# Performance work log

Measured on AMD Instinct MI355X. Metric: run time of the kernel, lower is better.

Reference implementation:

```python
import math
import jax
import jax.numpy as jnp
from jax import lax
import numpy as np

D_MODEL = 1024
BATCH = 4
SEQ = 4096
DEPTH = 4

GRID_W = 64
CTX_LEN = 256
EPS = 1e-6
N_BRANCH = 3
BRANCH_W = D_MODEL // 2
N_MOD = 9
D_FF = ((8 * D_MODEL // 3 + 255) // 256) * 256
CONV_W = 4
CONV_LEFT = 2
ML_HEADS = 4
ML_DV = BRANCH_W // ML_HEADS
ML_DK = ML_DV // 2
ML_QK = ML_HEADS * ML_DK
ML_V = BRANCH_W
ML_CHUNK = 64
LRU_WIDTH = BRANCH_W
LRU_BLOCKS = 8
LRU_BLOCK = LRU_WIDTH // LRU_BLOCKS
LRU_C = 8.0
DN_HEADS = 4
DN_DV = BRANCH_W // DN_HEADS
DN_DK = DN_DV
DN_K = DN_HEADS * DN_DK
DN_V = BRANCH_W
DN_CHUNK = 64
IN_WIDTHS = (ML_QK, ML_QK, ML_V, ML_V, 4 * ML_HEADS,
             LRU_WIDTH, LRU_WIDTH,
             DN_K, DN_K, DN_V, DN_V, 4 * DN_HEADS,
             N_BRANCH * D_MODEL)
D_IN = sum(IN_WIDTHS)


def rmsnorm(x, g):
    x32 = x.astype(jnp.float32)
    y = x32 * lax.rsqrt(jnp.mean(x32 * x32, axis=-1, keepdims=True) + EPS)
    return (y * g.astype(jnp.float32)).astype(x.dtype)


def l2norm(x):
    x32 = x.astype(jnp.float32)
    return (x32 * lax.rsqrt(jnp.sum(x32 * x32, axis=-1, keepdims=True) + EPS)).astype(x.dtype)


def modulate(x, g, shift, scale):
    return rmsnorm(x, g) * (1 + scale) + shift


def centred_conv(x, w):
    L = x.shape[1]
    xp = jnp.pad(x, ((0, 0), (CONV_LEFT, CONV_W - 1 - CONV_LEFT), (0, 0)))
    return sum(xp[:, j:j + L] * w[j] for j in range(CONV_W))


def to_chunks(a, T):
    B, L = a.shape[:2]
    return jnp.moveaxis(a.reshape((B, L // T, T) + a.shape[2:]), 1, 0)


def from_chunks(a):
    nc, B, T = a.shape[:3]
    return jnp.moveaxis(a, 0, 1).reshape((B, nc * T) + a.shape[3:])


def to_colmajor(a):
    B, S = a.shape[:2]
    rows = S // GRID_W
    a = a.reshape((B, rows, GRID_W) + a.shape[2:])
    return jnp.swapaxes(a, 1, 2).reshape((B, S) + a.shape[3:])


def from_colmajor(a):
    B, S = a.shape[:2]
    rows = S // GRID_W
    a = a.reshape((B, GRID_W, rows) + a.shape[2:])
    return jnp.swapaxes(a, 1, 2).reshape((B, S) + a.shape[3:])


def bidir_prefix(scan_fn, ctx_f, ctx_b, lat_f, lat_b, init):
    flip = lambda t: tuple(jnp.flip(a, axis=1) for a in t)
    st_f, yc_f = scan_fn(ctx_f, init)
    _, yl_f = scan_fn(lat_f, st_f)
    st_b, yc_b = scan_fn(flip(ctx_b), init)
    _, yl_b = scan_fn(flip(lat_b), st_b)
    return yc_f + jnp.flip(yc_b, axis=1), yl_f + jnp.flip(yl_b, axis=1)


def mlstm_scan(inp, state):
    dtype = inp[0].dtype
    q, k, v, ig, fg = (a.astype(jnp.float32) for a in inp)
    T = ML_CHUNK
    causal = jnp.tril(jnp.ones((T, T), dtype=bool))

    def step(carry, blk):
        C, n, m = carry
        qc, kc, vc, ic, fc = blk
        b = jnp.cumsum(jax.nn.log_sigmoid(fc), axis=1)
        logD = b[:, :, None, :] - b[:, None, :, :] + ic[:, None, :, :]
        logD = jnp.where(causal[None, :, :, None], logD, -jnp.inf)
        inter = b + m[:, None, :]
        m_t = jnp.maximum(inter, jnp.max(logD, axis=2))
        w_in = jnp.exp(inter - m_t)
        s = jnp.einsum('bthd,bshd->btsh', qc, kc) * jnp.exp(logD - m_t[:, :, None, :])
        num = jnp.einsum('btsh,bshv->bthv', s, vc) + w_in[..., None] * jnp.einsum('bthd,bhdv->bthv', qc, C)
        den = jnp.sum(s, axis=2) + w_in * jnp.einsum('bthd,bhd->bth', qc, n)
        h = num / jnp.maximum(jnp.abs(den), jnp.exp(-m_t))[..., None]
        bT = b[:, -1]
        log_ws = bT[:, None, :] - b + ic
        m_new = jnp.maximum(bT + m, jnp.max(log_ws, axis=1))
        ws = jnp.exp(log_ws - m_new[:, None, :])
        dec = jnp.exp(bT + m - m_new)
        C = dec[..., None, None] * C + jnp.einsum('bth,bthd,bthv->bhdv', ws, kc, vc)
        n = dec[..., None] * n + jnp.einsum('bth,bthd->bhd', ws, kc)
        return (C, n, m_new), h

    state, h = lax.scan(step, state, tuple(to_chunks(a, T) for a in (q, k, v, ig, fg)))
    return state, from_chunks(h).astype(dtype)


def _mlstm_prep(q, k, v, gt, gate_b):
    B, L, _ = q.shape
    q = q.reshape(B, L, ML_HEADS, ML_DK) * (ML_DK ** -0.5)
    k = k.reshape(B, L, ML_HEADS, ML_DK)
    v = v.reshape(B, L, ML_HEADS, ML_DV)
    gt = gt.reshape(B, L, 4, ML_HEADS) + gate_b
    return (q, k, v, gt[:, :, 0], gt[:, :, 2]), (q, k, v, gt[:, :, 1], gt[:, :, 3])


def _mlstm_out(h, o, norm_g):
    B, L = h.shape[:2]
    h = rmsnorm(h, norm_g.reshape(ML_HEADS, ML_DV)).reshape(B, L, ML_V)
    return h * jax.nn.sigmoid(o)


def mlstm_branch(pc, pl, gate_b, norm_g, with_ctx_out):
    fc, bc = _mlstm_prep(pc[0], pc[1], pc[2], pc[4], gate_b)
    fl, bl = _mlstm_prep(pl[0], pl[1], pl[2], pl[4], gate_b)
    B = pl[0].shape[0]
    init = (jnp.zeros((B, ML_HEADS, ML_DK, ML_DV), jnp.float32),
            jnp.zeros((B, ML_HEADS, ML_DK), jnp.float32),
            jnp.zeros((B, ML_HEADS), jnp.float32))
    hc, hl = bidir_prefix(mlstm_scan, fc, bc, fl, bl, init)
    yc = _mlstm_out(hc, pc[3], norm_g) if with_ctx_out else None
    return yc, _mlstm_out(hl, pl[3], norm_g)


def blockdiag(x, w):
    B, L, C = x.shape
    return jnp.einsum('blni,nij->blnj', x.reshape(B, L, LRU_BLOCKS, LRU_BLOCK), w).reshape(B, L, C)


def lru_scan(inp, h0):
    dtype = inp[1].dtype
    log_a, bx = (a.astype(jnp.float32) for a in inp)
    a = jnp.exp(log_a)
    bx = bx.at[:, 0].add(a[:, 0] * h0)
    comb = lambda l, r: (l[0] * r[0], r[0] * l[1] + r[1])
    _, h = lax.associative_scan(comb, (a, bx), axis=1)
    return h[:, -1], h.astype(dtype)


def _lru_prep(xb, conv_w, conv_b, w_a, b_a, w_x, b_x, lam):
    xc = centred_conv(xb, conv_w) + conv_b

    def direction(d):
        r = jax.nn.sigmoid(blockdiag(xc, w_a[d]) + b_a[d])
        i = jax.nn.sigmoid(blockdiag(xc, w_x[d]) + b_x[d])
        log_a = -LRU_C * jax.nn.softplus(-lam[d]) * r
        return (log_a, jnp.sqrt(-jnp.expm1(2 * log_a)) * (i * xc))

    return direction(0), direction(1)


def lru_branch(pc, pl, conv_w, conv_b, w_a, b_a, w_x, b_x, lam, with_ctx_out):
    fc, bc = _lru_prep(pc[0], conv_w, conv_b, w_a, b_a, w_x, b_x, lam)
    fl, bl = _lru_prep(pl[0], conv_w, conv_b, w_a, b_a, w_x, b_x, lam)
    init = jnp.zeros((pl[0].shape[0], LRU_WIDTH), jnp.float32)
    hc, hl = bidir_prefix(lru_scan, fc, bc, fl, bl, init)
    yc = hc * jax.nn.gelu(pc[1]) if with_ctx_out else None
    return yc, hl * jax.nn.gelu(pl[1])


def gdn_scan(inp, S0):
    dtype = inp[0].dtype
    q, k, v, g, beta = (a.astype(jnp.float32) for a in inp)
    T = DN_CHUNK
    incl = jnp.tril(jnp.ones((T, T), dtype=bool))
    strict = jnp.tril(jnp.ones((T, T), dtype=bool), -1)
    eye = jnp.eye(T, dtype=jnp.float32)

    def step(S, blk):
        qc, kc, vc, gc, bc = blk
        qc, kc, vc = (jnp.swapaxes(a, 1, 2) for a in (qc, kc, vc))
        gc, bc = jnp.swapaxes(gc, 1, 2), jnp.swapaxes(bc, 1, 2)
        G = jnp.cumsum(gc, axis=-1)
        diff = G[..., :, None] - G[..., None, :]
        gam = jnp.where(incl, jnp.exp(jnp.where(incl, diff, 0.0)), 0.0)
        A = jnp.where(strict, bc[..., :, None] * jnp.einsum('bhtd,bhsd->bhts', kc, kc) * gam, 0.0)
        rhs = jnp.concatenate([bc[..., None] * vc, bc[..., None] * kc * jnp.exp(G)[..., None]], axis=-1)
        sol = lax.linalg.triangular_solve(eye + A, rhs, left_side=True, lower=True, unit_diagonal=True)
        u, w = sol[..., :DN_DV], sol[..., DN_DV:]
        vnew = u - jnp.einsum('bhtk,bhkv->bhtv', w, S)
        o = (jnp.exp(G)[..., None] * jnp.einsum('bhtk,bhkv->bhtv', qc, S)
             + jnp.einsum('bhts,bhsv->bhtv', jnp.einsum('bhtk,bhsk->bhts', qc, kc) * gam, vnew))
        GT = G[..., -1]
        S = (jnp.exp(GT)[..., None, None] * S
             + jnp.einsum('bhs,bhsk,bhsv->bhkv', jnp.exp(GT[..., None] - G), kc, vnew))
        return S, jnp.swapaxes(o, 1, 2)

    S, o = lax.scan(step, S0, tuple(to_chunks(a, T) for a in (q, k, v, g, beta)))
    return S, from_chunks(o).astype(dtype)


def _gdn_prep(q, k, v, ba, conv_w, a_log, dt_bias):
    B, L, _ = q.shape
    qkv = jax.nn.silu(centred_conv(jnp.concatenate([q, k, v], axis=-1), conv_w))
    q, k, v = jnp.split(qkv, [DN_K, 2 * DN_K], axis=-1)
    q = l2norm(q.reshape(B, L, DN_HEADS, DN_DK)) * (DN_DK ** -0.5)
    k = l2norm(k.reshape(B, L, DN_HEADS, DN_DK))
    v = v.reshape(B, L, DN_HEADS, DN_DV)
    ba = ba.reshape(B, L, 4, DN_HEADS).astype(jnp.float32)
    beta = jax.nn.sigmoid(ba[:, :, 0:2])
    g = -jnp.exp(a_log.astype(jnp.float32)) * jax.nn.softplus(ba[:, :, 2:4] + dt_bias.astype(jnp.float32))
    return (q, k, v, g[:, :, 0], beta[:, :, 0]), (q, k, v, g[:, :, 1], beta[:, :, 1])


def _gdn_out(o, z, norm_g):
    B, L = o.shape[:2]
    z = z.reshape(B, L, DN_HEADS, DN_DV)
    return (rmsnorm(o, norm_g) * jax.nn.silu(z)).reshape(B, L, DN_V)


def dn_branch(pc, pl, conv_w, a_log, dt_bias, norm_g, with_ctx_out):
    fc, bc = _gdn_prep(pc[0], pc[1], pc[2], pc[4], conv_w, a_log, dt_bias)
    fl, bl = _gdn_prep(to_colmajor(pl[0]), to_colmajor(pl[1]), to_colmajor(pl[2]), to_colmajor(pl[4]),
# ... rest of the reference not shown
```

## Files before the change

### kernel.hip

```cpp
#include <hip/hip_runtime.h>
#include <hip/hip_cooperative_groups.h>
#include <cstdio>
namespace cg = cooperative_groups;

#define LAS __attribute__((address_space(3)))
#define DEVI __device__ __forceinline__
typedef unsigned short bf16_t;
typedef short bf16x8 __attribute__((ext_vector_type(8)));
typedef float f32x4 __attribute__((ext_vector_type(4)));
typedef float f32x2 __attribute__((ext_vector_type(2)));
typedef unsigned u32x4 __attribute__((ext_vector_type(4)));
typedef unsigned u32x2 __attribute__((ext_vector_type(2)));

constexpr int D = 1024, NBATCH = 4, SEQ = 4096, CTXL = 256, DEPTH = 4, DFF = 2816, DINP = 7936;
constexpr int MLAT = NBATCH * SEQ, MTOT = MLAT + NBATCH * CTXL;
constexpr int NCH = 68;
constexpr int C_MLQ = 0, C_MLK = 256, C_MLV = 512, C_MLO = 1024, C_MLG = 1536, C_LRX = 1552, C_LRY = 2064,
              C_DNQ = 2576, C_DNZ = 4112, C_DNBA = 4624, C_GATE = 4640, C_END = 7712;
constexpr float EPS = 1e-6f;

constexpr size_t SZ_WGU = (size_t)2 * DFF * D * 2, SZ_WDN = (size_t)D * DFF * 2;
constexpr size_t WS_MOD = 16384;
constexpr size_t WS_WGU = 1u << 20;
constexpr size_t WS_WDN = WS_WGU + 2 * SZ_WGU;
// ... 476 lines not shown
#pragma unroll
        for (int i = 0; i < 4; ++i) ss += x[i][0] * x[i][0] + x[i][1] * x[i][1] + x[i][2] * x[i][2] + x[i][3] * x[i][3];
        ss = wsum(ss); const float rs = rsqrtf(ss * (1.f / D) + EPS);
#pragma unroll
        for (int i = 0; i < 4; ++i) { const f32x4 h = x[i] * rs * qg[i] * (qs[i] + 1.f) + qa[i]; u32x2 w; w[0] = pk2(h[0], h[1]); w[1] = pk2(h[2], h[3]);
            *(u32x2*)(H + (size_t)row * D + co + 256 * i) = w; }
    }
}

DEVI void gdn_load(const bf16_t* P, const float* convw, int b, int c, int h, int dir, int want, bf16_t* sQ, bf16_t* sK, bf16_t* sKT, bf16_t* sVT, int tid) {
    const bool isctx = c < 4;
#pragma unroll
    for (int r = 0; r < 6; ++r) {
        const int task = tid + 512 * r, seg = r >> 1, rem = task & 1023, t = rem >> 4, cgp = rem & 15;
        if (seg == 0 && !(want & 1)) continue;
        if (seg == 1 && !(want & 6)) continue;
        if (seg == 2 && !(want & 8)) continue;
        int p = (isctx ? c : c - 4) * 64 + t; if (dir) p = (isctx ? 255 : 4095) - p;
        const int ch = seg * 512 + h * 128 + cgp * 8;
        float a[8];
#pragma unroll
        for (int e = 0; e < 8; ++e) a[e] = 0.f;
#pragma unroll
        for (int j = 0; j < 4; ++j) {
            const int row = pos_row(true, b, isctx, p + j - 2);
            if (row >= 0) {
                const u32x4 raw = *(const u32x4*)(P + (size_t)row * DINP + C_DNQ + ch); float x[8]; unpack8(raw, x);
                const f32x4 w0 = *(const f32x4*)(convw + j * 1536 + ch), w1 = *(const f32x4*)(convw + j * 1536 + ch + 4);
                a[0] += w0[0] * x[0]; a[1] += w0[1] * x[1]; a[2] += w0[2] * x[2]; a[3] += w0[3] * x[3];
                a[4] += w1[0] * x[4]; a[5] += w1[1] * x[5]; a[6] += w1[2] * x[6]; a[7] += w1[3] * x[7];
            }
        }
        float ss = 0.f;
#pragma unroll
        for (int e = 0; e < 8; ++e) { a[e] = silu(a[e]); ss += a[e] * a[e]; }
        if (seg < 2) {
            ss += __shfl_xor(ss, 1, 64); ss += __shfl_xor(ss, 2, 64); ss += __shfl_xor(ss, 4, 64); ss += __shfl_xor(ss, 8, 64);
            float inv = rsqrtf(ss + EPS); if (seg == 0) inv *= 0.08838834764831845f;
#pragma unroll
            for (int e = 0; e < 8; ++e) a[e] *= inv;
        }
        if (seg == 0) *(u32x4*)(sQ + t * 136 + cgp * 8) = pack8(a);
        else if (seg == 1) {
            if (want & 2) *(u32x4*)(sK + t * 136 + cgp * 8) = pack8(a);
            if (want & 4) {
#pragma unroll
                for (int e = 0; e < 8; ++e) sKT[tix(cgp * 8 + e, t)] = (bf16_t)f2bf(a[e]); }
        } else {
#pragma unroll
            for (int e = 0; e < 8; ++e) sVT[tix(cgp * 8 + e, t)] = (bf16_t)f2bf(a[e]);
        }
    }
}
DEVI void gdn_gates(const PW& p, const bf16_t* P, int l, int b, int c, int h, int dir, float* sc, int lane) {
    const int row = tok_row(true, dir, b, c, lane);
    const float bb = bf2f(P[(size_t)row * DINP + C_DNBA + dir * 4 + h]), aa = bf2f(P[(size_t)row * DINP + C_DNBA + 8 + dir * 4 + h]);
    const float beta = sigm(bb);
    const float g = -__expf(pin(20)[l * 8 + dir * 4 + h]) * softplus(aa + pin(21)[l * 8 + dir * 4 + h]);
    float G = g;
#pragma unroll
    for (int o = 1; o < 64; o <<= 1) { const float t = __shfl_up(G, o, 64); if (lane >= o) G += t; }
    const float GT = __shfl(G, 63, 64);
    sc[lane] = G; sc[64 + lane] = beta; sc[128 + lane] = __expf(G); sc[192 + lane] = __expf(GT - G); if (lane == 0) sc[256] = __expf(GT);
}

DEVI void gdn_prep_item(const PW& pw0, int l, int item, unsigned char* shm_in, int wv) {
    const PW p{opq64(pw0.ws)};
    unsigned char* shm = opq(shm_in);
    const int tid = MYTID, wid = __builtin_amdgcn_readfirstlane(tid >> 6), lane = tid & 63, fr = lane & 15, fq = lane >> 4;
    const int c = item % NCH, h = (item / NCH) & 3, b = (item / (NCH * 4)) & 3, dir = item / (NCH * 16);
    const bf16_t* P = (const bf16_t*)(p.ws + WS_P);
    bf16_t* sK = (bf16_t*)shm;
    bf16_t* sKT = (bf16_t*)(shm + 17408);
    bf16_t* sVT = (bf16_t*)(shm + 35840);
    float* sTm = (float*)(shm + 54272);
    bf16_t* sT1 = (bf16_t*)(shm + 71680);
    bf16_t* sT2 = (bf16_t*)(shm + 80896);
    bf16_t* sWT = (bf16_t*)(shm + 90112);
    bf16_t* sUT = (bf16_t*)(shm + 108544);
    float* sc = (float*)(shm + 126976);
    if (tid < 257) sc[tid] = ((const float*)(p.ws + WS_GATES))[(size_t)item * 320 + tid];
    gdn_load(P, pin(19) + (size_t)l * 4 * 1536, b, c, h, dir, 2 | 4 | 8, nullptr, sK, sKT, sVT, tid);
    lbar();
#pragma unroll
    for (int ti = 0; ti < 2; ++ti) {
        const int tile = wid * 2 + ti, mt = tile >> 2, nt = tile & 3;
        f32x4 acc = (f32x4){0.f, 0.f, 0.f, 0.f};
#pragma unroll
        for (int kk = 0; kk < 4; ++kk) acc = MFMA16(ldfrag(sK, 136, mt * 16, kk * 32, lane), ldfrag(sK, 136, nt * 16, kk * 32, lane), acc);
        const int s = nt * 16 + fr;
#pragma unroll
        for (int j = 0; j < 4; ++j) { const int t = mt * 16 + fq * 4 + j; sTm[t * 68 + s] = s < t ? sc[64 + t] * acc[j] * __expf(sc[t] - sc[s]) : 0.f; }
    }
    lbar();
    float* tmpY = (float*)sWT;
    if (wid < 4) {
        const int o = wid * 16, c = lane & 15;
        int lz; asm volatile("v_mov_b32 %0, 0" : "=v"(lz));
        const float* tm = sTm + lz;
        float x[16];
#pragma unroll
        for (int t = 0; t < 16; ++t) {
            float v = -sTm[(o + t) * 68 + o + c];
#pragma unroll
            for (int s4 = 0; s4 < (t + 3) / 4; ++s4) {
                const f32x4 a = *(const f32x4*)(tm + (o + t) * 68 + o + s4 * 4);
#pragma unroll
                for (int e = 0; e < 4; ++e) if (s4 * 4 + e < t) v -= a[e] * x[s4 * 4 + e];
            }
            x[t] = v;
        }
        asm volatile("s_waitcnt lgkmcnt(0)" ::: "memory");
        if (lane < 16) {
#pragma unroll
            for (int t = 0; t < 16; ++t) sTm[(o + t) * 68 + o + c] = x[t] + (t == c ? 1.f : 0.f);
        }
    }
    lbar();
    {
        const int blk = tid >> 8, r = (tid >> 4) & 15, c = tid & 15, ib = (blk ? 3 : 1) * 16, jb = ib - 16;
        float y = 0.f;
#pragma unroll
        for (int s2 = 0; s2 < 16; ++s2) y += sTm[(ib + r) * 68 + jb + s2] * sTm[(jb + s2) * 68 + jb + c];
        tmpY[blk * 272 + r * 17 + c] = y;
        lbar();
        float z = 0.f;
#pragma unroll
        for (int s2 = 0; s2 < 16; ++s2) z += sTm[(ib + r) * 68 + ib + s2] * tmpY[blk * 272 + s2 * 17 + c];
        lbar();
        sTm[(ib + r) * 68 + jb + c] = -z;
    }
    lbar();
    {
        float y[2];
#pragma unroll
// ... 6 lines not shown
        lbar();
#pragma unroll
        for (int u = 0; u < 2; ++u) { const int o = tid + 512 * u, r = o >> 5, c = o & 31; float a = 0.f;
#pragma unroll 8
            for (int s2 = 0; s2 < 32; ++s2) a += sTm[(32 + r) * 68 + 32 + s2] * tmpY[s2 * 33 + c];
            y[u] = a; }
#pragma unroll
        for (int u = 0; u < 2; ++u) { const int o = tid + 512 * u, r = o >> 5, c = o & 31; sTm[(32 + r) * 68 + c] = -y[u]; }
    }
    lbar();
#pragma unroll
    for (int u = 0; u < 8; ++u) {
        const int o = tid + 512 * u, t = o >> 6, s2 = o & 63; const float xv = sTm[t * 68 + s2], bt = sc[64 + s2];
        sT1[t * 72 + s2] = (bf16_t)f2bf(xv * bt * sc[128 + s2]); sT2[t * 72 + s2] = (bf16_t)f2bf(xv * bt);
    }
    lbar();
    bf16_t* GW = (bf16_t*)(p.ws + WS_H) + (size_t)item * 64 * 128;
    bf16_t* GU = (bf16_t*)(p.ws + WS_GU) + (size_t)item * 64 * 128;
    {
        const int tid2 = opaque(tid), lane = tid2 & 63, fr = lane & 15, fq = lane >> 4;
        const int mt = wid;
#pragma unroll
        for (int nt = 0; nt < 4; ++nt) {
            f32x4 aw = (f32x4){0.f, 0.f, 0.f, 0.f}, au = aw;
#pragma unroll
            for (int kk = 0; kk < 2; ++kk) { aw = MFMA16(ldfragT(sKT, mt * 16, kk * 32, lane), ldfrag(sT1, 72, nt * 16, kk * 32, lane), aw);
                au = MFMA16(ldfragT(sVT, mt * 16, kk * 32, lane), ldfrag(sT2, 72, nt * 16, kk * 32, lane), au); }
            const int t = nt * 16 + fr, r0 = mt * 16 + fq * 4; const float dec = sc[192 + t];
            u32x2 w; w[0] = pk2(aw[0], aw[1]); w[1] = pk2(aw[2], aw[3]); *(u32x2*)(GW + t * 128 + r0) = w;
            w[0] = pk2(au[0], au[1]); w[1] = pk2(au[2], au[3]); *(u32x2*)(GU + t * 128 + r0) = w;
#pragma unroll
            for (int j = 0; j < 4; ++j) { sWT[tix(r0 + j, t)] = (bf16_t)f2bf(aw[j] * dec); sUT[tix(r0 + j, t)] = (bf16_t)f2bf(au[j] * dec); }
        }
    }
    lbar();
    bf16_t* GB = (bf16_t*)(p.ws + WS_GB) + (size_t)item * 128 * 128;
    bf16_t* GN = (bf16_t*)(p.ws + WS_GN) + (size_t)item * 128 * 128;
    {
        const int tid2 = opaque(tid), lane = tid2 & 63, fr = lane & 15, fq = lane >> 4;
        const int mt = wid;
#pragma unroll
        for (int nt = 0; nt < 8; ++nt) {
            f32x4 ab = (f32x4){0.f, 0.f, 0.f, 0.f}, an = ab;
#pragma unroll
            for (int kk = 0; kk < 2; ++kk) { ab = MFMA16(ldfragT(sWT, mt * 16, kk * 32, lane), ldfragT(sKT, nt * 16, kk * 32, lane), ab);
                an = MFMA16(ldfragT(sKT, mt * 16, kk * 32, lane), ldfragT(sUT, nt * 16, kk * 32, lane), an); }
            const int cc = nt * 16 + fr, r0 = mt * 16 + fq * 4;
            u32x2 w; w[0] = pk2(-ab[0], -ab[1]); w[1] = pk2(-ab[2], -ab[3]); *(u32x2*)(GB + cc * 128 + r0) = w;
            w[0] = pk2(an[0], an[1]); w[1] = pk2(an[2], an[3]); *(u32x2*)(GN + cc * 128 + r0) = w;
        }
    }
    if (tid == 0) ((float*)(p.ws + WS_SM + SM_GDEC))[item] = sc[256];
    lbar();
}

DEVI void gdn_seq_unit(const PW& pw0, int unit, unsigned char* shm_in, int wv) {
    const PW p{opq64(pw0.ws)};
    unsigned char* shm = opq(shm_in);
    const int tid = MYTID, wid = __builtin_amdgcn_readfirstlane(tid >> 6), lane = tid & 63, fr = lane & 15, fq = lane >> 4;
    const int chain = unit >> 3, es = unit & 7;
    bf16_t* sS = (bf16_t*)shm;
    const bf16_t* GB = (const bf16_t*)(p.ws + WS_GB) + (size_t)chain * NCH * 16384;
    bf16_t* GN = (bf16_t*)(p.ws + WS_GN) + (size_t)chain * NCH * 16384;
    const float* GDEC = (const float*)(p.ws + WS_SM + SM_GDEC) + chain * NCH;
    f32x4 acc = (f32x4){0.f, 0.f, 0.f, 0.f};
    constexpr int PF = 4;
    bf16x8 an[PF][4]; u32x2 nn[PF]; float dn[PF];
    const size_t aoff = (size_t)(wid * 16 + fr) * 128 + fq * 8, noff = (size_t)(es * 16 + fr) * 128 + wid * 16 + fq * 4;
#pragma unroll
    for (int u = 0; u < PF; ++u) {
#pragma unroll
        for (int kk = 0; kk < 4; ++kk) an[u][kk] = *(const bf16x8*)(GB + (size_t)u * 16384 + aoff + kk * 32);
        nn[u] = *(const u32x2*)(GN + (size_t)u * 16384 + noff); dn[u] = GDEC[u];
    }
#pragma unroll 1
    for (int c0 = 0; c0 < NCH; c0 += PF) {
#pragma unroll
        for (int u = 0; u < PF; ++u) {
            const int c = c0 + u;
            bf16x8 a[4]; const u32x2 ncur = nn[u]; const float dcur = dn[u];
#pragma unroll
            for (int kk = 0; kk < 4; ++kk) a[kk] = an[u][kk];
            u32x2 sw; sw[0] = pk2(acc[0], acc[1]); sw[1] = pk2(acc[2], acc[3]);
            bf16_t* sb = sS + (c & 1) * (16 * 136);
            *(u32x2*)(sb + fr * 136 + wid * 16 + fq * 4) = sw;
            *(u32x2*)(GN + (size_t)c * 16384 + noff) = sw;
            if (c + PF < NCH) {
#pragma unroll
                for (int kk = 0; kk < 4; ++kk) an[u][kk] = *(const bf16x8*)(GB + (size_t)(c + PF) * 16384 + aoff + kk * 32);
                nn[u] = *(const u32x2*)(GN + (size_t)(c + PF) * 16384 + noff); dn[u] = GDEC[c + PF];
            }
            lbar();
            acc[0] = dcur * acc[0] + __uint_as_float(ncur[0] << 16); acc[1] = dcur * acc[1] + __uint_as_float(ncur[0] & 0xffff0000u);
            acc[2] = dcur * acc[2] + __uint_as_float(ncur[1] << 16); acc[3] = dcur * acc[3] + __uint_as_float(ncur[1] & 0xffff0000u);
#pragma unroll
            for (int kk = 0; kk < 4; ++kk) acc = MFMA16(a[kk], ldfrag(sb, 136, 0, kk * 32, lane), acc);
        }
    }
    lbar();
}

DEVI void gdn_out_item(const PW& pw0, int l, int item, unsigned char* shm_in, int wv, int dry = 0) {
    const PW p{opq64(pw0.ws)};
    unsigned char* shm = opq(shm_in);
    const int tid = MYTID, wid = __builtin_amdgcn_readfirstlane(tid >> 6), lane = tid & 63, fr = lane & 15, fq = lane >> 4;
    const int j = item % NCH, h = (item / NCH) & 3, b = item / (NCH * 4);
    bf16_t* P = (bf16_t*)(p.ws + WS_P);
    bf16_t* sQ = (bf16_t*)shm;
    bf16_t* sK = (bf16_t*)(shm + 17408);
    bf16_t* sST = (bf16_t*)(shm + 34816);
    bf16_t* sW = (bf16_t*)(shm + 69632);
    bf16_t* sVN = (bf16_t*)(shm + 87040);
    bf16_t* sA2 = (bf16_t*)(shm + 105472);
    float* sO = (float*)(shm + 114688);
    float* sc = (float*)(shm + 148480);
#pragma unroll 1
    for (int dir = 0; dir < 2; ++dir) {
        const int c = dir_chunk(dir, j);
        const int it2 = ((dir * 4 + b) * 4 + h) * NCH + c;
        if (tid < 257) sc[tid] = ((const float*)(p.ws + WS_GATES))[(size_t)it2 * 320 + tid];
        gdn_load(P, pin(19) + (size_t)l * 4 * 1536, b, c, h, dir, 1 | 2, sQ, sK, nullptr, nullptr, tid);
        const bf16_t* GS = (const bf16_t*)(p.ws + WS_GN) + (size_t)it2 * 16384;
        const bf16_t* GW = (const bf16_t*)(p.ws + WS_H) + (size_t)it2 * 8192;
        const bf16_t* GU = (const bf16_t*)(p.ws + WS_GU) + (size_t)it2 * 8192;
#pragma unroll
        for (int r = 0; r < 4; ++r) { const int idx = tid + 512 * r, row = idx >> 4, cg8 = (idx & 15) * 8; *(u32x4*)(sST + row * 136 + cg8) = *(const u32x4*)(GS + row * 128 + cg8); }
#pragma unroll
        for (int r = 0; r < 2; ++r) { const int idx = tid + 512 * r, row = idx >> 4, cg8 = (idx & 15) * 8; *(u32x4*)(sW + row * 136 + cg8) = *(const u32x4*)(GW + row * 128 + cg8); }
        u32x2 ur4[4];
#pragma unroll
        for (int nt = 0; nt < 4; ++nt) ur4[nt] = *(const u32x2*)(GU + (nt * 16 + fr) * 128 + wid * 16 + fq * 4);
        lbar();
        {
            const int mt = wid;
#pragma unroll
            for (int nt = 0; nt < 4; ++nt) {
                const u32x2 ur = ur4[nt];
                f32x4 a = (f32x4){0.f, 0.f, 0.f, 0.f};
#pragma unroll
                for (int kk = 0; kk < 4; ++kk) a = MFMA16(ldfrag(sST, 136, mt * 16, kk * 32, lane), ldfrag(sW, 136, nt * 16, kk * 32, lane), a);
                const int t = nt * 16 + fr, e0 = mt * 16 + fq * 4;
                sVN[(e0 + 0) * 72 + t] = (bf16_t)f2bf(__uint_as_float(ur[0] << 16) - a[0]); sVN[(e0 + 1) * 72 + t] = (bf16_t)f2bf(__uint_as_float(ur[0] & 0xffff0000u) - a[1]);
                sVN[(e0 + 2) * 72 + t] = (bf16_t)f2bf(__uint_as_float(ur[1] << 16) - a[2]); sVN[(e0 + 3) * 72 + t] = (bf16_t)f2bf(__uint_as_float(ur[1] & 0xffff0000u) - a[3]);
            }
#pragma unroll
            for (int ti = 0; ti < 2; ++ti) {
                const int tile = wid * 2 + ti, m2 = tile >> 2, n2 = tile & 3;
                f32x4 a = (f32x4){0.f, 0.f, 0.f, 0.f};
#pragma unroll
                for (int kk = 0; kk < 4; ++kk) a = MFMA16(ldfrag(sQ, 136, m2 * 16, kk * 32, lane), ldfrag(sK, 136, n2 * 16, kk * 32, lane), a);
                const int s = n2 * 16 + fr;
#pragma unroll
                for (int jj = 0; jj < 4; ++jj) { const int t = m2 * 16 + fq * 4 + jj; sA2[t * 72 + s] = (bf16_t)f2bf(s <= t ? a[jj] * __expf(sc[t] - sc[s]) : 0.f); }
            }
        }
        lbar();
        {
            const int nt = wid;
#pragma unroll
            for (int mt = 0; mt < 4; ++mt) {
                f32x4 a = (f32x4){0.f, 0.f, 0.f, 0.f};
#pragma unroll
                for (int kk = 0; kk < 4; ++kk) a = MFMA16(ldfrag(sQ, 136, mt * 16, kk * 32, lane), ldfrag(sST, 136, nt * 16, kk * 32, lane), a);
#pragma unroll
                for (int jj = 0; jj < 4; ++jj) a[jj] *= sc[128 + mt * 16 + fq * 4 + jj];
#pragma unroll
                for (int kk = 0; kk < 2; ++kk) a = MFMA16(ldfrag(sA2, 72, mt * 16, kk * 32, lane), ldfrag(sVN, 72, nt * 16, kk * 32, lane), a);
                const int e = nt * 16 + fr;
#pragma unroll
                for (int jj = 0; jj < 4; ++jj) { const int t = mt * 16 + fq * 4 + jj; const int i = dir ? 63 - t : t; if (dir) sO[i * 132 + e] += a[jj]; else sO[i * 132 + e] = a[jj]; }
            }
        }
        lbar();
    }
    {
        const int i = tid >> 3, e0 = (tid & 7) * 16;
        float v[16], ss = 0.f;
#pragma unroll
        for (int e = 0; e < 16; ++e) { v[e] = sO[i * 132 + e0 + e]; ss += v[e] * v[e]; }
        ss += __shfl_xor(ss, 1, 64); ss += __shfl_xor(ss, 2, 64); ss += __shfl_xor(ss, 4, 64);
        const float rs = rsqrtf(ss * (1.f / 128.f) + EPS);
        const int row = tok_row(true, 0, b, j, i);
        bf16_t* zp = P + (size_t)row * DINP + C_DNZ + h * 128 + e0;
        const float* g = pin(22) + l * 128 + e0;
#pragma unroll
        for (int half = 0; half < 2; ++half) {
            float z[8]; unpack8(*(const u32x4*)(zp + half * 8), z); float o[8];
#pragma unroll
            for (int e = 0; e < 8; ++e) o[e] = v[half * 8 + e] * rs * g[half * 8 + e] * z[e];
            bf16_t* zd = dry ? (bf16_t*)(p.ws + WS_GB) + (size_t)row * 512 + h * 128 + e0 : zp;
            *(u32x4*)(zd + half * 8) = pack8(o);
        }
    }
    lbar();
}

DEVI float ml_gates(const PW& p, const bf16_t* P, int l, int b, int c, int h, int dir, float* sc, int lane) {
    const int row = tok_row(false, dir, b, c, lane);
    const float ig = bf2f(P[(size_t)row * DINP + C_MLG + dir * 4 + h]) + pin(10)[l * 16 + dir * 4 + h];
    const float fg = bf2f(P[(size_t)row * DINP + C_MLG + (2 + dir) * 4 + h]) + pin(10)[l * 16 + (2 + dir) * 4 + h];
    float bb = logsig(fg);
#pragma unroll
    for (int o = 1; o < 64; o <<= 1) { const float t = __shfl_up(bb, o, 64); if (lane >= o) bb += t; }
    sc[lane] = bb; sc[64 + lane] = ig;
    return __shfl(bb, 63, 64);
}
DEVI void ml_prep_item(const PW& pw0, int l, int item, unsigned char* shm_in, int wv) {
    const PW p{opq64(pw0.ws)};
    unsigned char* shm = opq(shm_in);
    const int tid = MYTID, wid = __builtin_amdgcn_readfirstlane(tid >> 6), lane = tid & 63, fr = lane & 15, fq = lane >> 4;
    const int c = item % NCH, h = (item / NCH) & 3, b = (item / (NCH * 4)) & 3, dir = item / (NCH * 16);
    const bf16_t* P = (const bf16_t*)(p.ws + WS_P);
    bf16_t* sKT = (bf16_t*)shm;
    bf16_t* sVT = (bf16_t*)(shm + 9216);
    float* sc = (float*)(shm + 27648);
    const float* gp = (const float*)(p.ws + WS_GATES) + (size_t)(2176 + item) * 320;
    if (tid < 64) sc[128 + tid] = gp[128 + tid];
    {
        const int t = tid >> 3, cg8 = (tid & 7) * 8; const int row = tok_row(false, dir, b, c, t);
        float x[8]; unpack8(*(const u32x4*)(P + (size_t)row * DINP + C_MLK + h * 64 + cg8), x);
#pragma unroll
        for (int e = 0; e < 8; ++e) sKT[tix(cg8 + e, t)] = (bf16_t)f2bf(x[e]);
    }
#pragma unroll
    for (int r = 0; r < 2; ++r) {
        const int idx = tid + 512 * r, t = idx >> 4, cg8 = (idx & 15) * 8; const int row = tok_row(false, dir, b, c, t);
        float x[8]; unpack8(*(const u32x4*)(P + (size_t)row * DINP + C_MLV + h * 128 + cg8), x); const float w = gp[128 + t];
#pragma unroll
        for (int e = 0; e < 8; ++e) sVT[tix(cg8 + e, t)] = (bf16_t)f2bf(x[e] * w);
    }
    lbar();
    float* KV = (float*)(p.ws + WS_Y) + (size_t)item * 8192;
    {
        const int nt = wid;
#pragma unroll
        for (int mt = 0; mt < 4; ++mt) {
            f32x4 a = (f32x4){0.f, 0.f, 0.f, 0.f};
#pragma unroll
            for (int kk = 0; kk < 2; ++kk) a = MFMA16(ldfragT(sKT, mt * 16, kk * 32, lane), ldfragT(sVT, nt * 16, kk * 32, lane), a);
            *(f32x4*)(KV + (nt * 16 + fr) * 64 + mt * 16 + fq * 4) = a;
        }
    }
    if (tid < 64) { float s = 0.f;
        for (int t = 0; t < 64; ++t) s += sc[128 + t] * bf2f(sKT[tix(tid, t)]);
        ((float*)(p.ws + WS_SM + SM_MN))[item * 64 + tid] = s; }
    lbar();
}
// ... 325 lines not shown
            const unsigned tg = og / nx;
            if (og + 1u == (tg + 1u) * nx) xb_add(&bar[XB_TOPGEN], 1u);
            else XB_SPIN(xb_ld(&bar[XB_TOPGEN]) == tg, bar);
            __builtin_amdgcn_fence(__ATOMIC_ACQUIRE, "agent");
            xb_add(&bar[XB_XGEN(x)], 1u);
            asm volatile("s_waitcnt vmcnt(0)" ::: "memory");
        } else {
            XB_SPIN(xb_ld(&bar[XB_XGEN(x)]) == gen, bar);
            __builtin_amdgcn_fence(__ATOMIC_ACQUIRE, "agent");
            asm volatile("s_waitcnt vmcnt(0)" ::: "memory");
        }
    }
    __syncthreads();
}

__global__ void __launch_bounds__(512) mega(Params p) {
    extern __shared__ __attribute__((aligned(16))) unsigned char shm[];
    cg::grid_group grid = cg::this_grid();
    const int wv = __builtin_amdgcn_readfirstlane(threadIdx.x >> 6);
    const int G = gridDim.x, nwaves = G * 8, nthreads = G * 512;
#define TIDS const int tid = MYTID, wid = tid >> 6, lane = tid & 63, gwave = blockIdx.x * 8 + wid, gtid = blockIdx.x * 512 + tid; (void)gtid; (void)gwave; (void)lane;
    LAS unsigned char* lds = (LAS unsigned char*)shm;
#define WSQ unsigned char* ws = opq64(pw.ws); bf16_t* Hb = (bf16_t*)(ws + WS_H); bf16_t* Pb = (bf16_t*)(ws + WS_P); float* Yb = (float*)(ws + WS_Y); (void)Hb; (void)Pb; (void)Yb;

    const PW pw{p.ws};
    unsigned* bar = (unsigned*)p.ws;
    volatile LAS unsigned* xst = (volatile LAS unsigned*)((LAS unsigned char*)shm + (LDS_BYTES - 16));
    if (threadIdx.x == 0) { xst[0] = 0u; xst[1] = 0u; (void)xb_add(&bar[XB_XCNT(xb_xcc_id())], 1u); }
    __syncthreads();
    for (int rep = 0; rep < REP_CVT; ++rep) {
    mod_phase(pw, shm, wv);
    { TIDS convert_phase(pw, 0, shm, gwave, nwaves, wid, lane); }
    }
    grid.sync();
    { TIDS rowwise_phase(pw, 0, MTOT, 0, 0, 0.f, 0, 0, 0, 0, 0, gwave, nwaves, lane); }
    gsync(bar, xst, G, wv);

#pragma unroll 1
    for (int l = 0; l < DEPTH; ++l) {
        const bool last = l == DEPTH - 1;
#pragma unroll 1
        for (int f = 0; f < 2; ++f) {
            if (f == 1) {
                { WSQ pg8::Gemm g{Hb, (const bf16_t*)(ws + WS_WIN), 68, 31, D, D, 1, 0, 0, 0, 0, D, 0}; pg8::Order S; S.init(68, 31, 1, G, blockIdx.x);
                  pg8::EpiInProj E{Pb, DINP}; for (int rep = 0; rep < REP_GEMM; ++rep) pg8::gemm_phase(lds, g, S, E, wv); }
                gsync(bar, xst, G, wv);
                { TIDS gate_phase(pw, l, gwave, nwaves, lane); }
                gsync(bar, xst, G, wv);
#pragma unroll 1
                for (int rep2 = 0; rep2 < REP_PREPSEQ; ++rep2) {
#pragma unroll 1
                for (int rep = 0; rep < REP_PREP; ++rep)
                {
                    for (int it = blockIdx.x; it < 2176; it += G) for (int r3 = 0; r3 < REP_GDNP; ++r3) gdn_prep_item(pw, l, it, shm, wv);
                    for (int it = (blockIdx.x + G / 2) % G; it < 2176; it += G) for (int r3 = 0; r3 < REP_MLP; ++r3) ml_prep_item(pw, l, it, shm, wv);
                    for (int it = (blockIdx.x + G / 4) % G; it < 1088; it += G) for (int r3 = 0; r3 < REP_LRU0; ++r3) lru_item(pw, l, it, 0, shm, wv);
                }
                gsync(bar, xst, G, wv);
                for (int u = blockIdx.x; u < 256; u += G) gdn_seq_unit(pw, u, shm, wv);
                { TIDS ml_seq(pw, gtid, nthreads); }
                { TIDS lru_seq(pw, gtid, nthreads); }
                gsync(bar, xst, G, wv);
                }
                for (int it = blockIdx.x; it < 1088; it += G) { if (last && (it % NCH) < 4) continue; if (DRY_GO) gdn_out_item(pw, l, it, shm, wv, 1); gdn_out_item(pw, l, it, shm, wv); }
                for (int it = (blockIdx.x + G / 4) % G; it < 1088; it += G) { if (last && (it % NCH) < 4) continue; if (DRY_MO) ml_out_item(pw, l, it, shm, wv, 1); ml_out_item(pw, l, it, shm, wv); }
                for (int it = (blockIdx.x + G / 2) % G; it < 1088; it += G) { if (last && ((it >> 2) % NCH) < 4) continue; if (DRY_LO) lru_item(pw, l, it, 1, shm, wv, 1); lru_item(pw, l, it, 1, shm, wv); }
                gsync(bar, xst, G, wv);
                const int nM = last ? 64 : 68;
                { WSQ pg8::Gemm g{Pb, (const bf16_t*)(ws + WS_WBR), nM, 4, 512, DINP, 3, C_MLO, C_LRY, C_DNZ, D * 512, 512, 0}; pg8::Order S; S.init(nM, 4, 3, G, blockIdx.x);
                  pg8::EpiBranch E{Pb, (bf16_t*)Yb, Hb}; for (int rep = 0; rep < REP_BR; ++rep) pg8::gemm_phase(lds, g, S, E, wv); }
                gsync(bar, xst, G, wv);
                { WSQ pg8::Gemm g{Hb, (const bf16_t*)(ws + WS_WOUT), 64, 4, D, D, 1, 0, 0, 0, 0, D, 0}; pg8::Order S; S.init(64, 4, 1, G, blockIdx.x);
                  pg8::EpiBf16Y E{(bf16_t*)Yb, D}; for (int rep = 0; rep < REP_GEMM; ++rep) pg8::gemm_phase(lds, g, S, E, wv); }
                if (!last) { WSQ pg8::Gemm g{Hb, (const bf16_t*)(ws + WS_WOUT), 4, 4, 256, D, 4, 0, 0, 0, 256, D, 256}; pg8::Order S; S.init(4, 4, 4, G, blockIdx.x, 64, 1);
                  pg8::EpiF32 E{(float*)(ws + WS_GB), D, MLAT, (size_t)1024 * D}; pg8::gemm_phase(lds, g, S, E, wv); }
                gsync(bar, xst, G, wv);
                { TIDS if (DRY_ROW) { rowwise_phase(pw, 1, nM * 256, l, 5, 1.f, 3, l, 4, 6, 4, gwave, nwaves, lane, 1); } rowwise_phase(pw, 1, nM * 256, l, 5, 1.f, 3, l, 4, 6, 4, gwave, nwaves, lane); }
                gsync(bar, xst, G, wv);
            }
            const int nM = (last && f == 1) ? 64 : 68;
            { WSQ pg8::Gemm g{Hb, (const bf16_t*)(ws + WS_WGU + f * SZ_WGU), nM, 22, D, D, 1, 0, 0, 0, 0, D, 0}; pg8::Order S; S.init(nM, 22, 1, G, blockIdx.x);
              pg8::EpiSwiGLU E{Pb, DFF}; for (int rep = 0; rep < REP_GU; ++rep) pg8::gemm_phase(lds, g, S, E, wv); }
            gsync(bar, xst, G, wv);
            { WSQ pg8::Gemm g{Pb, (const bf16_t*)(ws + WS_WDN + f * SZ_WDN), 64, 4, DFF, DFF, 1, 0, 0, 0, 0, DFF, 0}; pg8::Order S; S.init(64, 4, 1, G, blockIdx.x);
              pg8::EpiBf16Y E{(bf16_t*)Yb, D}; for (int rep = 0; rep < REP_DN; ++rep) pg8::gemm_phase(lds, g, S, E, wv); }
            if (nM == 68) { WSQ pg8::Gemm g{Pb, (const bf16_t*)(ws + WS_WDN + f * SZ_WDN), 4, 4, 256, DFF, 11, 0, 0, 0, 256, DFF, 256}; pg8::Order S; S.init(4, 4, 11, G, blockIdx.x, 64, 1);
              pg8::EpiF32 E{(float*)(ws + WS_GB), D, MLAT, (size_t)1024 * D}; for (int rep = 0; rep < REP_DNC; ++rep) pg8::gemm_phase(lds, g, S, E, wv); }
            gsync(bar, xst, G, wv);
            if (f == 0) { TIDS if (DRY_ROW) { rowwise_phase(pw, 1, nM * 256, l, 2, 0.5f, 1, l, 2, 3, 11, gwave, nwaves, lane, 1); } rowwise_phase(pw, 1, nM * 256, l, 2, 0.5f, 1, l, 2, 3, 11, gwave, nwaves, lane); }
            else if (!last) { { TIDS if (DRY_ROW) { rowwise_phase(pw, 1, nM * 256, l, 8, 0.5f, 5, l + 1, 0, 0, 11, gwave, nwaves, lane, 1); } rowwise_phase(pw, 1, nM * 256, l, 8, 0.5f, 5, l + 1, 0, 0, 11, gwave, nwaves, lane); } for (int rep = 0; rep < REP_CVT; ++rep) { TIDS convert_phase(pw, l + 1, shm, gwave, nwaves, wid, lane); } }
            else { TIDS rowwise_phase(pw, 2, MLAT, l, 8, 0.5f, 5, 0, 0, 0, 0, gwave, nwaves, lane); }
            gsync(bar, xst, G, wv);
        }
    }
}

extern "C" void kernel_launch(void* const* d_in, const int* in_sizes, int n_in, void* d_out, int out_size, void* d_ws, size_t ws_size, hipStream_t stream) {
    static int grid = 0;
    if (grid == 0) {
        if (n_in != 25 || ws_size < WS_END) { fprintf(stderr, "kernel_launch: unexpected n_in %d or ws_size %zu (need %zu)\n", n_in, ws_size, (size_t)WS_END); grid = -1; return; }
        int dev = 0, cus = 0, per_cu = 0;
        hipGetDevice(&dev); hipDeviceGetAttribute(&cus, hipDeviceAttributeMultiprocessorCount, dev);
        if (hipFuncSetAttribute((const void*)mega, hipFuncAttributeMaxDynamicSharedMemorySize, LDS_BYTES) != hipSuccess) { fprintf(stderr, "kernel_launch: hipFuncSetAttribute failed\n"); grid = -1; return; }
        if (hipOccupancyMaxActiveBlocksPerMultiprocessor(&per_cu, (const void*)mega, 512, LDS_BYTES) != hipSuccess || per_cu < 1) { fprintf(stderr, "kernel_launch: occupancy query failed (%d)\n", per_cu); per_cu = 1; }
        (void)hipGetLastError();
        grid = cus * per_cu;
    }
    if (grid < 0) return;
    if (hipMemsetAsync(d_ws, 0, 16384, stream) != hipSuccess) { fprintf(stderr, "kernel_launch: memset failed\n"); return; }
    Params p{};
    for (int i = 0; i < 25; ++i) p.in[i] = (const float*)d_in[i];
    p.out = (float*)d_out; p.ws = (unsigned char*)d_ws;
    void* args[] = {&p};
    hipError_t e = hipLaunchCooperativeKernel((const void*)mega, dim3(grid), dim3(512), args, LDS_BYTES, stream);
    if (e != hipSuccess) fprintf(stderr, "cooperative launch failed: %s (grid %d)\n", hipGetErrorString(e), grid);
}
```

Before: 8.506 ms.

## Software-pipeline GDN prep and output loads across items via register prefetch

Splits the GDN chunk loader into an issue stage that loads raw inputs into registers and a finish stage that applies conv, silu and norm and writes LDS. The prep and output loops become persistent per-block loops that issue the global loads for the next item (or the next direction) before the current item's MFMA work, so memory latency overlaps compute. This raises register pressure and may lower occupancy or cause spills. It also drops the REP/DRY debug repeat hooks for these two phases.

```diff
diff --git a/kernel.hip b/kernel.hip
--- a/kernel.hip
+++ b/kernel.hip
@@ -552,6 +552,57 @@
         }
     }
 }
+struct GdnRaw { u32x4 r[4][4]; float g; };
+DEVI void gdn_ld_issue(const bf16_t* P, const float* gates, int b, int c, int h, int dir, int seg_lo, GdnRaw& R, int tid) {
+    const bool isctx = c < 4;
+#pragma unroll
+    for (int tk = 0; tk < 4; ++tk) {
+        const int r = seg_lo * 2 + tk, task = tid + 512 * r, seg = r >> 1, rem = task & 1023, t = rem >> 4, cgp = rem & 15;
+        int p = (isctx ? c : c - 4) * 64 + t; if (dir) p = (isctx ? 255 : 4095) - p;
+        const int ch = seg * 512 + h * 128 + cgp * 8;
+#pragma unroll
+        for (int j = 0; j < 4; ++j) { const int row = pos_row(true, b, isctx, p + j - 2); R.r[tk][j] = (u32x4){0u, 0u, 0u, 0u};
+            if (row >= 0) R.r[tk][j] = *(const u32x4*)(P + (size_t)row * DINP + C_DNQ + ch); }
+    }
+    R.g = 0.f; if (tid < 257) R.g = gates[tid];
+}
+DEVI void gdn_ld_finish(const GdnRaw& R, const float* convw, int h, int seg_lo, int want, bf16_t* sQ, bf16_t* sK, bf16_t* sKT, bf16_t* sVT, float* sc, int tid) {
+#pragma unroll
+    for (int tk = 0; tk < 4; ++tk) {
+        const int r = seg_lo * 2 + tk, task = tid + 512 * r, seg = r >> 1, rem = task & 1023, t = rem >> 4, cgp = rem & 15;
+        const int ch = seg * 512 + h * 128 + cgp * 8;
+        float a[8];
+#pragma unroll
+        for (int e = 0; e < 8; ++e) a[e] = 0.f;
+#pragma unroll
+        for (int j = 0; j < 4; ++j) {
+            float x[8]; unpack8(R.r[tk][j], x);
+            const f32x4 w0 = *(const f32x4*)(convw + j * 1536 + ch), w1 = *(const f32x4*)(convw + j * 1536 + ch + 4);
+            a[0] += w0[0] * x[0]; a[1] += w0[1] * x[1]; a[2] += w0[2] * x[2]; a[3] += w0[3] * x[3];
+            a[4] += w1[0] * x[4]; a[5] += w1[1] * x[5]; a[6] += w1[2] * x[6]; a[7] += w1[3] * x[7];
+        }
+        float ss = 0.f;
+#pragma unroll
+        for (int e = 0; e < 8; ++e) { a[e] = silu(a[e]); ss += a[e] * a[e]; }
+        if (seg < 2) {
+            ss += __shfl_xor(ss, 1, 64); ss += __shfl_xor(ss, 2, 64); ss += __shfl_xor(ss, 4, 64); ss += __shfl_xor(ss, 8, 64);
+            float inv = rsqrtf(ss + EPS); if (seg == 0) inv *= 0.08838834764831845f;
+#pragma unroll
+            for (int e = 0; e < 8; ++e) a[e] *= inv;
+        }
+        if (seg == 0) *(u32x4*)(sQ + t * 136 + cgp * 8) = pack8(a);
+        else if (seg == 1) {
+            if (want & 2) *(u32x4*)(sK + t * 136 + cgp * 8) = pack8(a);
+            if (want & 4) {
+#pragma unroll
+                for (int e = 0; e < 8; ++e) sKT[tix(cgp * 8 + e, t)] = (bf16_t)f2bf(a[e]); }
+        } else {
+#pragma unroll
+            for (int e = 0; e < 8; ++e) sVT[tix(cgp * 8 + e, t)] = (bf16_t)f2bf(a[e]);
+        }
+    }
+    if (tid < 257) sc[tid] = R.g;
+}
 DEVI void gdn_gates(const PW& p, const bf16_t* P, int l, int b, int c, int h, int dir, float* sc, int lane) {
     const int row = tok_row(true, dir, b, c, lane);
     const float bb = bf2f(P[(size_t)row * DINP + C_DNBA + dir * 4 + h]), aa = bf2f(P[(size_t)row * DINP + C_DNBA + 8 + dir * 4 + h]);
@@ -564,12 +615,18 @@
     sc[lane] = G; sc[64 + lane] = beta; sc[128 + lane] = __expf(G); sc[192 + lane] = __expf(GT - G); if (lane == 0) sc[256] = __expf(GT);
 }
 
-DEVI void gdn_prep_item(const PW& pw0, int l, int item, unsigned char* shm_in, int wv) {
+DEVI void gdn_prep_all(const PW& pw0, int l, int first, int G, unsigned char* shm_in, int wv) {
+    GdnRaw R;
+    if (first < 2176) { const PW p{opq64(pw0.ws)}; const int tid = MYTID; const int c = first % NCH, h = (first / NCH) & 3, b = (first / (NCH * 4)) & 3, dir = first / (NCH * 16);
+        gdn_ld_issue((const bf16_t*)(p.ws + WS_P), (const float*)(p.ws + WS_GATES) + (size_t)first * 320, b, c, h, dir, 1, R, tid); }
+#pragma unroll 1
+    for (int item = first; item < 2176; item += G) {
     const PW p{opq64(pw0.ws)};
     unsigned char* shm = opq(shm_in);
     const int tid = MYTID, wid = __builtin_amdgcn_readfirstlane(tid >> 6), lane = tid & 63, fr = lane & 15, fq = lane >> 4;
-    const int c = item % NCH, h = (item / NCH) & 3, b = (item / (NCH * 4)) & 3, dir = item / (NCH * 16);
     const bf16_t* P = (const bf16_t*)(p.ws + WS_P);
+    const float* GATES = (const float*)(p.ws + WS_GATES);
+    const int h = (item / NCH) & 3;
     bf16_t* sK = (bf16_t*)shm;
     bf16_t* sKT = (bf16_t*)(shm + 17408);
     bf16_t* sVT = (bf16_t*)(shm + 35840);
@@ -579,8 +636,10 @@
     bf16_t* sWT = (bf16_t*)(shm + 90112);
     bf16_t* sUT = (bf16_t*)(shm + 108544);
     float* sc = (float*)(shm + 126976);
-    if (tid < 257) sc[tid] = ((const float*)(p.ws + WS_GATES))[(size_t)item * 320 + tid];
-    gdn_load(P, pin(19) + (size_t)l * 4 * 1536, b, c, h, dir, 2 | 4 | 8, nullptr, sK, sKT, sVT, tid);
+    gdn_ld_finish(R, pin(19) + (size_t)l * 4 * 1536, h, 1, 2 | 4 | 8, nullptr, sK, sKT, sVT, sc, tid);
+    __builtin_amdgcn_sched_barrier(0);
+    { const int nxt = item + G; if (nxt < 2176) { const int c2 = nxt % NCH, h2 = (nxt / NCH) & 3, b2 = (nxt / (NCH * 4)) & 3, dir2 = nxt / (NCH * 16); gdn_ld_issue(P, GATES + (size_t)nxt * 320, b2, c2, h2, dir2, 1, R, opaque(tid)); } }
+    __builtin_amdgcn_sched_barrier(0);
     lbar();
 #pragma unroll
     for (int ti = 0; ti < 2; ++ti) {
@@ -693,6 +752,7 @@
     }
     if (tid == 0) ((float*)(p.ws + WS_SM + SM_GDEC))[item] = sc[256];
     lbar();
+    }
 }
 
 DEVI void gdn_seq_unit(const PW& pw0, int unit, unsigned char* shm_in, int wv) {
@@ -741,36 +801,59 @@
     lbar();
 }
 
-DEVI void gdn_out_item(const PW& pw0, int l, int item, unsigned char* shm_in, int wv, int dry = 0) {
-    const PW p{opq64(pw0.ws)};
-    unsigned char* shm = opq(shm_in);
-    const int tid = MYTID, wid = __builtin_amdgcn_readfirstlane(tid >> 6), lane = tid & 63, fr = lane & 15, fq = lane >> 4;
+struct GdnOutRaw { GdnRaw L; u32x4 st[4]; u32x4 w[2]; u32x2 ur[4]; };
+DEVI void gdn_out_issue(const PW& p, int item, int dir, GdnOutRaw& R, int tid) {
+    const int lane = tid & 63, fr = lane & 15, fq = lane >> 4, wid = tid >> 6;
     const int j = item % NCH, h = (item / NCH) & 3, b = item / (NCH * 4);
-    bf16_t* P = (bf16_t*)(p.ws + WS_P);
-    bf16_t* sQ = (bf16_t*)shm;
-    bf16_t* sK = (bf16_t*)(shm + 17408);
-    bf16_t* sST = (bf16_t*)(shm + 34816);
-    bf16_t* sW = (bf16_t*)(shm + 69632);
-    bf16_t* sVN = (bf16_t*)(shm + 87040);
-    bf16_t* sA2 = (bf16_t*)(shm + 105472);
-    float* sO = (float*)(shm + 114688);
-    float* sc = (float*)(shm + 148480);
+    const int c = dir_chunk(dir, j);
+    const int it2 = ((dir * 4 + b) * 4 + h) * NCH + c;
+    gdn_ld_issue((const bf16_t*)(p.ws + WS_P), (const float*)(p.ws + WS_GATES) + (size_t)it2 * 320, b, c, h, dir, 0, R.L, tid);
+    const bf16_t* GS = (const bf16_t*)(p.ws + WS_GN) + (size_t)it2 * 16384;
+    const bf16_t* GW = (const bf16_t*)(p.ws + WS_H) + (size_t)it2 * 8192;
+    const bf16_t* GU = (const bf16_t*)(p.ws + WS_GU) + (size_t)it2 * 8192;
+#pragma unroll
+    for (int r = 0; r < 4; ++r) { const int idx = tid + 512 * r, row = idx >> 4, cg8 = (idx & 15) * 8; R.st[r] = *(const u32x4*)(GS + row * 128 + cg8); }
+#pragma unroll
+    for (int r = 0; r < 2; ++r) { const int idx = tid + 512 * r, row = idx >> 4, cg8 = (idx & 15) * 8; R.w[r] = *(const u32x4*)(GW + row * 128 + cg8); }
+#pragma unroll
+    for (int nt = 0; nt < 4; ++nt) R.ur[nt] = *(const u32x2*)(GU + (nt * 16 + fr) * 128 + wid * 16 + fq * 4);
+}
+DEVI void gdn_out_all(const PW& pw0, int l, int first, int G, bool skipctx, unsigned char* shm_in, int wv) {
+    const int dry = 0;
+    GdnOutRaw R;
+    int item = first;
+    while (item < 1088 && skipctx && (item % NCH) < 4) item += G;
+    if (item < 1088) { const PW p{opq64(pw0.ws)}; gdn_out_issue(p, item, 0, R, MYTID); }
+#pragma unroll 1
+    while (item < 1088) {
+    int nitem = item + G;
+    while (nitem < 1088 && skipctx && (nitem % NCH) < 4) nitem += G;
 #pragma unroll 1
     for (int dir = 0; dir < 2; ++dir) {
-        const int c = dir_chunk(dir, j);
-        const int it2 = ((dir * 4 + b) * 4 + h) * NCH + c;
-        if (tid < 257) sc[tid] = ((const float*)(p.ws + WS_GATES))[(size_t)it2 * 320 + tid];
-        gdn_load(P, pin(19) + (size_t)l * 4 * 1536, b, c, h, dir, 1 | 2, sQ, sK, nullptr, nullptr, tid);
-        const bf16_t* GS = (const bf16_t*)(p.ws + WS_GN) + (size_t)it2 * 16384;
-        const bf16_t* GW = (const bf16_t*)(p.ws + WS_H) + (size_t)it2 * 8192;
-        const bf16_t* GU = (const bf16_t*)(p.ws + WS_GU) + (size_t)it2 * 8192;
-#pragma unroll
-        for (int r = 0; r < 4; ++r) { const int idx = tid + 512 * r, row = idx >> 4, cg8 = (idx & 15) * 8; *(u32x4*)(sST + row * 136 + cg8) = *(const u32x4*)(GS + row * 128 + cg8); }
-#pragma unroll
-        for (int r = 0; r < 2; ++r) { const int idx = tid + 512 * r, row = idx >> 4, cg8 = (idx & 15) * 8; *(u32x4*)(sW + row * 136 + cg8) = *(const u32x4*)(GW + row * 128 + cg8); }
+        const PW p{opq64(pw0.ws)};
+        unsigned char* shm = opq(shm_in);
+        const int tid = MYTID, wid = __builtin_amdgcn_readfirstlane(tid >> 6), lane = tid & 63, fr = lane & 15, fq = lane >> 4;
+        const int j = item % NCH, h = (item / NCH) & 3, b = item / (NCH * 4);
+        bf16_t* P = (bf16_t*)(p.ws + WS_P);
+        bf16_t* sQ = (bf16_t*)shm;
+        bf16_t* sK = (bf16_t*)(shm + 17408);
+        bf16_t* sST = (bf16_t*)(shm + 34816);
+        bf16_t* sW = (bf16_t*)(shm + 69632);
+        bf16_t* sVN = (bf16_t*)(shm + 87040);
+        bf16_t* sA2 = (bf16_t*)(shm + 105472);
+        float* sO = (float*)(shm + 114688);
+        float* sc = (float*)(shm + 148480);
+        gdn_ld_finish(R.L, pin(19) + (size_t)l * 4 * 1536, h, 0, 1 | 2, sQ, sK, nullptr, nullptr, sc, tid);
+#pragma unroll
+        for (int r = 0; r < 4; ++r) { const int idx = tid + 512 * r, row = idx >> 4, cg8 = (idx & 15) * 8; *(u32x4*)(sST + row * 136 + cg8) = R.st[r]; }
+#pragma unroll
+        for (int r = 0; r < 2; ++r) { const int idx = tid + 512 * r, row = idx >> 4, cg8 = (idx & 15) * 8; *(u32x4*)(sW + row * 136 + cg8) = R.w[r]; }
         u32x2 ur4[4];
 #pragma unroll
-        for (int nt = 0; nt < 4; ++nt) ur4[nt] = *(const u32x2*)(GU + (nt * 16 + fr) * 128 + wid * 16 + fq * 4);
+        for (int nt = 0; nt < 4; ++nt) ur4[nt] = R.ur[nt];
+        __builtin_amdgcn_sched_barrier(0);
+        if (dir == 0) gdn_out_issue(p, item, 1, R, opaque(tid)); else if (nitem < 1088) gdn_out_issue(p, nitem, 0, R, opaque(tid));
+        __builtin_amdgcn_sched_barrier(0);
         lbar();
         {
             const int mt = wid;
@@ -814,6 +897,13 @@
         }
         lbar();
     }
+    {
+        const PW p{opq64(pw0.ws)};
+        unsigned char* shm = opq(shm_in);
+        const int tid = MYTID;
+        const int j = item % NCH, h = (item / NCH) & 3, b = item / (NCH * 4);
+        bf16_t* P = (bf16_t*)(p.ws + WS_P);
+        float* sO = (float*)(shm + 114688);
     {
         const int i = tid >> 3, e0 = (tid & 7) * 16;
         float v[16], ss = 0.f;
@@ -834,6 +924,9 @@
         }
     }
     lbar();
+    }
+    item = nitem;
+    }
 }
 
 DEVI float ml_gates(const PW& p, const bf16_t* P, int l, int b, int c, int h, int dir, float* sc, int lane) {
@@ -1265,7 +1358,7 @@
 #pragma unroll 1
                 for (int rep = 0; rep < REP_PREP; ++rep)
                 {
-                    for (int it = blockIdx.x; it < 2176; it += G) for (int r3 = 0; r3 < REP_GDNP; ++r3) gdn_prep_item(pw, l, it, shm, wv);
+                    gdn_prep_all(pw, l, blockIdx.x, G, shm, wv);
                     for (int it = (blockIdx.x + G / 2) % G; it < 2176; it += G) for (int r3 = 0; r3 < REP_MLP; ++r3) ml_prep_item(pw, l, it, shm, wv);
                     for (int it = (blockIdx.x + G / 4) % G; it < 1088; it += G) for (int r3 = 0; r3 < REP_LRU0; ++r3) lru_item(pw, l, it, 0, shm, wv);
                 }
@@ -1275,7 +1368,7 @@
                 { TIDS lru_seq(pw, gtid, nthreads); }
                 gsync(bar, xst, G, wv);
                 }
-                for (int it = blockIdx.x; it < 1088; it += G) { if (last && (it % NCH) < 4) continue; if (DRY_GO) gdn_out_item(pw, l, it, shm, wv, 1); gdn_out_item(pw, l, it, shm, wv); }
+                gdn_out_all(pw, l, blockIdx.x, G, last, shm, wv);
                 for (int it = (blockIdx.x + G / 4) % G; it < 1088; it += G) { if (last && (it % NCH) < 4) continue; if (DRY_MO) ml_out_item(pw, l, it, shm, wv, 1); ml_out_item(pw, l, it, shm, wv); }
                 for (int it = (blockIdx.x + G / 2) % G; it < 1088; it += G) { if (last && ((it >> 2) % NCH) < 4) continue; if (DRY_LO) lru_item(pw, l, it, 1, shm, wv, 1); lru_item(pw, l, it, 1, shm, wv); }
                 gsync(bar, xst, G, wv);
```

Measured after the change: 8.238 ms. -3.1%, faster.
